# Optimization experiments

Measured on AMD Instinct MI355X. Metric: run time of the kernel, lower is better.

The kernel has to match this reference:

```python
"""Hybrid bidirectional encoder trunk: DEPTH layers of a Hymba-style parallel-head-group block.

Per layer (pre-RMSNorm everywhere, plain residual adds):
  x = x + 1/2 * SwiGLU_1(RMSNorm(x))                       (macaron first half-step FFN)
  h = RMSNorm(x); [q|k|v|u] = h @ W_in                    (one combined input projection)
  a = windowed GQA(q,k,v) over |i-j|<=128 with per-head sink logit and shared T5 relative bias
  s = GLU(GELU(S5_fwd(u) + S5_bwd(u) + D*u))               (bidirectional complex-diagonal MIMO SSM)
  x = x + concat(RMSNorm(a), RMSNorm(s)) @ W_out          (one output projection)
  x = x + 1/2 * SwiGLU_2(RMSNorm(x))                       (macaron second half-step FFN)
Final RMSNorm.
Input x: (BATCH, SEQ, D_MODEL) float32. Output: (BATCH, SEQ, D_MODEL).
"""
import math
import jax, jax.numpy as jnp
from jax import lax

D_MODEL = 1024
BATCH = 8
SEQ = 4096
DEPTH = 4

D_MIX = D_MODEL
N_HEADS = 8
N_KV_HEADS = 2
HEAD_DIM = 64
D_ATTN = N_HEADS * HEAD_DIM
D_KV = N_KV_HEADS * HEAD_DIM
D_SSM = D_MIX - D_ATTN
SSM_GROUP = 16
N_SSM_GROUPS = D_SSM // SSM_GROUP
SSM_STATE = 64
N_DIR = 2
WINDOW = 128
BLOCK = 128
N_BUCKETS = 32
MAX_DISTANCE = 128
D_FF = 2816
D_IN = D_ATTN + 2 * D_KV + D_SSM
EPS = 1e-6
NEG_INF = -1e30


def rms_norm(x, g):
    xf = x.astype(jnp.float32)
    y = xf * lax.rsqrt(jnp.mean(xf * xf, axis=-1, keepdims=True) + EPS)
    return (y * g.astype(jnp.float32)).astype(x.dtype)


def swiglu(x, w_gate, w_up, w_down):
    return (jax.nn.silu(x @ w_gate) * (x @ w_up)) @ w_down


def t5_bucket(rel):
    """Bidirectional T5 bucket of rel = key_pos - query_pos (int32 array)."""
    half = N_BUCKETS // 2
    max_exact = half // 2
    ret = jnp.where(rel > 0, half, 0)
    n = jnp.abs(rel)
    nf = jnp.maximum(n, 1).astype(jnp.float32)
    large = max_exact + (jnp.log(nf / max_exact) / math.log(MAX_DISTANCE / max_exact)
                         * (half - max_exact)).astype(jnp.int32)
    large = jnp.minimum(large, half - 1)
    return ret + jnp.where(n < max_exact, n, large)


def banded_attention(q, k, v, sink, bias):
    """q: (B,L,H,Dh); k,v: (B,L,KV,Dh); sink: (H,); bias: (H,BLOCK,3*BLOCK). Returns (B,L,D_ATTN)."""
    b, l = q.shape[0], q.shape[1]
    nb = l // BLOCK
    grp = N_HEADS // N_KV_HEADS
    qb = q.reshape(b, nb, BLOCK, N_KV_HEADS, grp, HEAD_DIM)

    def windows(t):
        tb = t.reshape(b, nb, BLOCK, N_KV_HEADS, HEAD_DIM)
        pad = jnp.pad(tb, ((0, 0), (1, 1), (0, 0), (0, 0), (0, 0)))
        return jnp.concatenate([pad[:, :-2], pad[:, 1:-1], pad[:, 2:]], axis=2)

    kw, vw = windows(k), windows(v)
    s = jnp.einsum('bnqkgd,bnskd->bnkgqs', qb, kw).astype(jnp.float32) * (HEAD_DIM ** -0.5)
    s = s + bias.astype(jnp.float32).reshape(N_KV_HEADS, grp, BLOCK, 3 * BLOCK)
    qpos = jnp.arange(BLOCK)[:, None]
    kpos = jnp.arange(3 * BLOCK)[None, :] - BLOCK
    in_band = jnp.abs(kpos - qpos) <= WINDOW
    kabs = jnp.arange(nb)[:, None] * BLOCK + kpos
    k_valid = (kabs >= 0) & (kabs < l)
    mask = in_band[None] & k_valid[:, None, :]
    s = jnp.where(mask[None, :, None, None], s, NEG_INF)
    sink_b = sink.astype(jnp.float32).reshape(N_KV_HEADS, grp, 1, 1)
    m = jnp.maximum(jnp.max(s, axis=-1, keepdims=True), sink_b)
    p = jnp.exp(s - m)
    denom = jnp.sum(p, axis=-1, keepdims=True) + jnp.exp(sink_b - m)
    p = (p / denom).astype(v.dtype)
    o = jnp.einsum('bnkgqs,bnskd->bnqkgd', p, vw)
    return o.reshape(b, l, D_ATTN)


def _scan_combine(e1, e2):
    a1r, a1i, b1r, b1i = e1
    a2r, a2i, b2r, b2i = e2
    return (a2r * a1r - a2i * a1i,
            a2r * a1i + a2i * a1r,
            a2r * b1r - a2i * b1i + b2r,
            a2r * b1i + a2i * b1r + b2i)


def s5_direction(u, a_re, a_im, log_dt, b_re, b_im, c_re, c_im, reverse):
    """u: (B,L,G,H) f32; a: (G,P); log_dt: (G,); b: (G,P,H); c: (G,H,P). Returns Re(C state): (B,L,G,H)."""
    dt = jnp.exp(log_dt)[:, None]
    mag = jnp.exp(dt * a_re)
    ab_re = mag * jnp.cos(dt * a_im)
    ab_im = mag * jnp.sin(dt * a_im)
    den = a_re * a_re + a_im * a_im
    nr, ni = ab_re - 1.0, ab_im
    k_re = (nr * a_re + ni * a_im) / den
    k_im = (ni * a_re - nr * a_im) / den
    bb_re = k_re[..., None] * b_re - k_im[..., None] * b_im
    bb_im = k_re[..., None] * b_im + k_im[..., None] * b_re
    x_re = jnp.einsum('blgh,gph->blgp', u, bb_re)
    x_im = jnp.einsum('blgh,gph->blgp', u, bb_im)
    shape = x_re.shape
    elems = (jnp.broadcast_to(ab_re, shape), jnp.broadcast_to(ab_im, shape), x_re, x_im)
    _, _, s_re, s_im = lax.associative_scan(_scan_combine, elems, reverse=reverse, axis=1)
    return jnp.einsum('blgp,ghp->blgh', s_re, c_re) - jnp.einsum('blgp,ghp->blgh', s_im, c_im)


def s5_mixer(u, a_re, a_im, log_dt, b_re, b_im, c_re, c_im, d, w_glu, b_glu):
    """u: (B,L,D_SSM). Direction-stacked params have leading dim 2 (fwd, bwd). Returns (B,L,D_SSM)."""
    bsz, l = u.shape[0], u.shape[1]
    f32 = jnp.float32
    uf = u.astype(f32)
    ug = uf.reshape(bsz, l, N_SSM_GROUPS, SSM_GROUP)
    y = jnp.zeros_like(ug)
    for di, rev in ((0, False), (1, True)):
        y = y + s5_direction(ug, a_re[di].astype(f32), a_im[di].astype(f32), log_dt[di].astype(f32),
                             b_re[di].astype(f32), b_im[di].astype(f32),
                             c_re[di].astype(f32), c_im[di].astype(f32), rev)
    y = y.reshape(bsz, l, D_SSM) + d.astype(f32) * uf
    z = jax.nn.gelu(y)
    out = z * jax.nn.sigmoid(z @ w_glu.astype(f32) + b_glu.astype(f32))
    return out.astype(u.dtype)


def setup_inputs(seed: int = 0) -> dict:
    key = jax.random.key(seed)
    ks = iter(jax.random.split(key, 40))
    f32 = jnp.float32

    def nrm(shape, scale):
        return jax.random.normal(next(ks), shape, f32) * scale

    def gain(shape):
        return 1.0 + 0.02 * jax.random.normal(next(ks), shape, f32)

    L, D, G, P, H = DEPTH, D_MODEL, N_SSM_GROUPS, SSM_STATE, SSM_GROUP
    a_re_init = -0.5 * jnp.ones((L, N_DIR, G, P), f32)
    a_im_init = jnp.broadcast_to(jnp.pi * jnp.arange(P, dtype=f32), (L, N_DIR, G, P))
    return {
        "x": nrm((BATCH, SEQ, D), 1.0),
        "rel_bias_table": nrm((N_BUCKETS, N_HEADS), 0.5),
        "ffn1_norm": gain((L, D)),
        "ffn1_w_gate": nrm((L, D, D_FF), D ** -0.5),
        "ffn1_w_up": nrm((L, D, D_FF), D ** -0.5),
        "ffn1_w_down": nrm((L, D_FF, D), D_FF ** -0.5),
        "mix_norm": gain((L, D)),
        "w_in": nrm((L, D, D_IN), D ** -0.5),
        "attn_sink": nrm((L, N_HEADS), 0.5),
        "ssm_a_re": a_re_init - 0.02 * jnp.abs(jax.random.normal(next(ks), (L, N_DIR, G, P), f32)),
        "ssm_a_im": a_im_init + 0.01 * jax.random.normal(next(ks), (L, N_DIR, G, P), f32),
        "ssm_log_dt": jax.random.uniform(next(ks), (L, N_DIR, G), f32, math.log(1e-3), math.log(1e-1)),
        "ssm_b_re": nrm((L, N_DIR, G, P, H), (2.0 * H) ** -0.5),
        "ssm_b_im": nrm((L, N_DIR, G, P, H), (2.0 * H) ** -0.5),
        "ssm_c_re": nrm((L, N_DIR, G, H, P), (2.0 * P) ** -0.5),
        "ssm_c_im": nrm((L, N_DIR, G, H, P), (2.0 * P) ** -0.5),
        "ssm_d": nrm((L, D_SSM), 1.0),
        "ssm_w_glu": nrm((L, D_SSM, D_SSM), D_SSM ** -0.5),
        "ssm_b_glu": nrm((L, D_SSM), 0.01),
        "attn_out_norm": gain((L, D_ATTN)),
        "ssm_out_norm": gain((L, D_SSM)),
        "w_out": nrm((L, D_MIX, D), D_MIX ** -0.5),
        "ffn2_norm": gain((L, D)),
        "ffn2_w_gate": nrm((L, D, D_FF), D ** -0.5),
        "ffn2_w_up": nrm((L, D, D_FF), D ** -0.5),
        "ffn2_w_down": nrm((L, D_FF, D), D_FF ** -0.5),
        "final_norm": gain((D,)),
    }


def reference(x, rel_bias_table, ffn1_norm, ffn1_w_gate, ffn1_w_up, ffn1_w_down, mix_norm, w_in,
              attn_sink, ssm_a_re, ssm_a_im, ssm_log_dt, ssm_b_re, ssm_b_im, ssm_c_re, ssm_c_im,
              ssm_d, ssm_w_glu, ssm_b_glu, attn_out_norm, ssm_out_norm, w_out, ffn2_norm,
              ffn2_w_gate, ffn2_w_up, ffn2_w_down, final_norm):
    bsz, l = x.shape[0], x.shape[1]
    rel = (jnp.arange(3 * BLOCK)[None, :] - BLOCK) - jnp.arange(BLOCK)[:, None]
    bias = jnp.transpose(rel_bias_table[t5_bucket(rel)], (2, 0, 1))
    split_pts = [D_ATTN, D_ATTN + D_KV, D_ATTN + 2 * D_KV]
    for i in range(DEPTH):
        x = x + 0.5 * swiglu(rms_norm(x, ffn1_norm[i]), ffn1_w_gate[i], ffn1_w_up[i], ffn1_w_down[i])
        h = rms_norm(x, mix_norm[i])
        proj = h @ w_in[i]
        q, k, v, u = jnp.split(proj, split_pts, axis=-1)
        attn = banded_attention(q.reshape(bsz, l, N_HEADS, HEAD_DIM),
                                k.reshape(bsz, l, N_KV_HEADS, HEAD_DIM),
                                v.reshape(bsz, l, N_KV_HEADS, HEAD_DIM),
                                attn_sink[i], bias)
        ssm = s5_mixer(u, ssm_a_re[i], ssm_a_im[i], ssm_log_dt[i], ssm_b_re[i], ssm_b_im[i],
                       ssm_c_re[i], ssm_c_im[i], ssm_d[i], ssm_w_glu[i], ssm_b_glu[i])
        mixed = jnp.concatenate([rms_norm(attn, attn_out_norm[i]), rms_norm(ssm, ssm_out_norm[i])], axis=-1)
        x = x + mixed @ w_out[i]
        x = x + 0.5 * swiglu(rms_norm(x, ffn2_norm[i]), ffn2_w_gate[i], ffn2_w_up[i], ffn2_w_down[i])
    return rms_norm(x, final_norm)
```

## Files before the change

kernel.hip:

```cpp
#include <hip/hip_runtime.h>
#include <hip/hip_cooperative_groups.h>
#include <cstdio>
#include <cstdint>
namespace cg = cooperative_groups;
namespace pg8 {
#define PG8_LAS __attribute__((address_space(3)))
typedef unsigned short bf16_t;
typedef short bf16x8 __attribute__((ext_vector_type(8)));
typedef float f32x4 __attribute__((ext_vector_type(4)));
typedef unsigned u32x4 __attribute__((ext_vector_type(4)));
constexpr int BM = 256, BK = 64, HALF = 128, HTB = HALF * BK * 2  , STAGE_BYTES = 8 * HTB, NXCD = 8, WGM = 8;

__host__ __device__ __forceinline__ int lds_byte(int r, int c) { const int st = (r >> 4) * 2 + (c >> 5), rr = r & 15, cc = c & 31, ob = rr * 64 + cc * 2; return st * 1024 + (ob ^ (((ob >> 9) & 1) << 5)); }
__host__ __device__ __forceinline__ void stage_rc(int b, int& R, int& C) { const int st = b / 1024, sb = b % 1024, swz = sb ^ (((sb >> 9) & 1) << 5); R = (st >> 1) * 16 + swz / 64; C = (st & 1) * 32 + (swz % 64) / 2; }
__host__ __device__ __forceinline__ int perm32(int rho) { const int n = rho >> 4, i = rho & 15; return 8 * (i >> 2) + 4 * n + (i & 3); }

struct Unit { int pm, pn; };
struct Gemm { const bf16_t* A; const bf16_t* Bt; int M, N, K; };

struct StaticOrder {
    int nM, nN, nwg, G, c;
    __host__ __device__ void init(int M, int N, int G_, int c_) { nM = M / BM; nN = N / BM; nwg = nM * nN; G = G_; c = c_; }
    __host__ __device__ bool next(int i, Unit& u) const {
        const long L = (long)i * G + c; if (L >= nwg) return false;
// ... 21 lines not shown
}
__device__ __forceinline__ float row_rstd8(const float* ssq2, int row, int fq) {
    const f32x2 v = *(const f32x2*)(ssq2 + ((size_t)(fq & 1) * 32768 + row) * 4 + 2 * (fq >> 1));
    float s = v[0] + v[1];
    s += __shfl_xor(s, 16); s += __shfl_xor(s, 32);
    return __builtin_amdgcn_rsqf(s * (1.0f / 512.0f) + RMS_EPS);
}

struct EpiSwiGLU {
    static constexpr bool PERM = true, AFTER_DRAIN = false, MIDK = false;
    bf16_t* H; const float* ssq;
    __device__ __forceinline__ void operator()(const f32x4 (&acc)[2][2][4][2], const Unit& u, int wr, int wc, int fr, int fq) const {
        const int row0 = u.pm * BM + wr * 64 + fr, hc = u.pn * 128 + wc * 32 + 8 * fq;
        float rsv[8];
#pragma unroll
        for (int i = 0; i < 8; ++i) rsv[i] = row_rstd16(ssq, row0 + (i >> 2) * HALF + (i & 3) * 16, fq);
#pragma unroll
        for (int ai = 0; ai < 2; ++ai)
#pragma unroll
            for (int m = 0; m < 4; ++m) {
                const int row = row0 + ai * HALF + m * 16;
                const float rs = rsv[ai * 4 + m];
                float o[8];
#pragma unroll
                for (int n = 0; n < 2; ++n)
#pragma unroll
                    for (int j = 0; j < 4; ++j) { const float g = acc[ai][0][m][n][j] * rs, up = acc[ai][1][m][n][j] * rs; o[4 * n + j] = g * fast_sigmoid(g) * up; }
                u32x4 w; w.x = cvt_pk_bf16(o[0], o[1]); w.y = cvt_pk_bf16(o[2], o[3]); w.z = cvt_pk_bf16(o[4], o[5]); w.w = cvt_pk_bf16(o[6], o[7]);
                *(u32x4*)(H + (size_t)row * 2816 + hc) = w;
            }
    }
};

template <bool ROWSCALE, bool FINAL, bool MIDK_ = false> struct EpiResid {
    static constexpr bool PERM = false, AFTER_DRAIN = false, MIDK = MIDK_;
    float* x; bf16_t* xb; float* ssq; const float* ssq2; float scale;
    __device__ __forceinline__ void mid(f32x4 (&acc)[2][2][4][2], const Unit& u, int wr, int wc, int fr, int fq) const {
        const int row0 = u.pm * BM + wr * 64 + fr;
#pragma unroll
        for (int ai = 0; ai < 2; ++ai) {
            float iv[4];
#pragma unroll
            for (int m = 0; m < 4; ++m) iv[m] = 1.0f / row_rstd8(ssq2, row0 + ai * HALF + m * 16, fq);
#pragma unroll
            for (int m = 0; m < 4; ++m)
#pragma unroll
                for (int bj = 0; bj < 2; ++bj)
#pragma unroll
                    for (int n = 0; n < 2; ++n) acc[ai][bj][m][n] *= iv[m];
            asm volatile("" ::: "memory");
        }
    }
    __device__ __forceinline__ void operator()(const f32x4 (&acc)[2][2][4][2], const Unit& u, int wr, int wc, int fr, int fq) const {
        const int row0 = u.pm * BM + wr * 64 + fr, col0 = u.pn * BM + wc * 32 + 4 * fq;
        float scv[8];
#pragma unroll
        for (int i = 0; i < 8; ++i) scv[i] = ROWSCALE ? row_rstd8(ssq2, row0 + (i >> 2) * HALF + (i & 3) * 16, fq) : scale;
#pragma unroll
        for (int ai = 0; ai < 2; ++ai) {
            f32x4 xv[4][2][2];
#pragma unroll
            for (int m = 0; m < 4; ++m)
#pragma unroll
                for (int bj = 0; bj < 2; ++bj)
#pragma unroll
                    for (int n = 0; n < 2; ++n) xv[m][bj][n] = *(const f32x4*)(x + (size_t)(row0 + ai * HALF + m * 16) * 1024 + col0 + bj * HALF + n * 16);
#pragma unroll
            for (int m = 0; m < 4; ++m) {
                const int row = row0 + ai * HALF + m * 16;
                const float sc = scv[ai * 4 + m];
                float ss = 0.f;
#pragma unroll
                for (int bj = 0; bj < 2; ++bj)
#pragma unroll
                    for (int n = 0; n < 2; ++n) {
                        const size_t off = (size_t)row * 1024 + col0 + bj * HALF + n * 16;
                        const f32x4 o = xv[m][bj][n] + acc[ai][bj][m][n] * sc;
                        *(f32x4*)(x + off) = o;
                        if (FINAL) { u32x2 w; w.x = cvt_pk_bf16(o[0], o[1]); w.y = cvt_pk_bf16(o[2], o[3]); *(u32x2*)(xb + off) = w;
                            ss += (o[0] * o[0] + o[1] * o[1]) + (o[2] * o[2] + o[3] * o[3]); }
                    }
                if (FINAL) { ss += __shfl_xor(ss, 16); ss += __shfl_xor(ss, 32); if (fq == 0) ssq[((size_t)u.pn * 32768 + row) * 4 + wc] = ss; }
            }
        }
    }
};

struct EpiProj {
    static constexpr bool PERM = true, AFTER_DRAIN = false, MIDK = false;
    bf16_t* proj; bf16_t* vT; const float* ssq;
    __device__ __forceinline__ void operator()(const f32x4 (&acc)[2][2][4][2], const Unit& u, int wr, int wc, int fr, int fq) const {
        const int row0 = u.pm * BM + wr * 64 + fr;
        float rsv[8];
#pragma unroll
        for (int i = 0; i < 8; ++i) rsv[i] = row_rstd16(ssq, row0 + (i >> 2) * HALF + (i & 3) * 16, fq);
#pragma unroll
        for (int ai = 0; ai < 2; ++ai)
#pragma unroll
            for (int m = 0; m < 4; ++m) {
                const int row = row0 + ai * HALF + m * 16;
                const float rs = rsv[ai * 4 + m];
#pragma unroll
                for (int bj = 0; bj < 2; ++bj) {
                    const f32x4 v0 = acc[ai][bj][m][0] * rs, v1 = acc[ai][bj][m][1] * rs;
                    u32x4 w; w.x = cvt_pk_bf16(v0[0], v0[1]); w.y = cvt_pk_bf16(v0[2], v0[3]); w.z = cvt_pk_bf16(v1[0], v1[1]); w.w = cvt_pk_bf16(v1[2], v1[3]);
                    if (u.pn == 2 && bj == 1) {
                        const int vc = wc * 32 + 8 * fq, b = row >> 12, t = row & 4095;
                        bf16_t* dst = vT + ((size_t)(b * 2 + (vc >> 6)) * 64 + (vc & 63)) * 4096 + t;
                        dst[0 * 4096] = (bf16_t)(w.x & 0xffffu); dst[1 * 4096] = (bf16_t)(w.x >> 16);
                        dst[2 * 4096] = (bf16_t)(w.y & 0xffffu); dst[3 * 4096] = (bf16_t)(w.y >> 16);
                        dst[4 * 4096] = (bf16_t)(w.z & 0xffffu); dst[5 * 4096] = (bf16_t)(w.z >> 16);
                        dst[6 * 4096] = (bf16_t)(w.w & 0xffffu); dst[7 * 4096] = (bf16_t)(w.w >> 16);
                    } else {
                        *(u32x4*)(proj + (size_t)row * 1280 + u.pn * BM + bj * HALF + wc * 32 + 8 * fq) = w;
                    }
// ... 65 lines not shown
#pragma unroll
    for (int a = 0; a < 2; ++a)
#pragma unroll
        for (int b = 0; b < 2; ++b)
#pragma unroll
            for (int m = 0; m < 4; ++m)
#pragma unroll
                for (int n = 0; n < 2; ++n) acc[a][b][m][n] = (f32x4){0.f, 0.f, 0.f, 0.f};
    bf16x8 At[4][2], B0[2][2], B1[2][2];
    const char* cA = (const char*)g.A + (size_t)cur.pm * tstep; const char* cB = (const char*)g.Bt + (size_t)cur.pn * tstep;
    S.a_ready(cur);
    if constexpr (SP2) {
        PG8_STAGE(PG8_SB(0, 0), cB, voffB); PG8_STAGE(PG8_SB(0, 1), cB + hstep, voffB); PG8_STAGE(PG8_SA(0, 0), cA, voffA); PG8_STAGE(PG8_SA(0, 1), cA + hstep, voffA);
        if (wr == 1) PG8_BAR;
        PG8_WAIT_V(2); PG8_BAR;
        PG8_STAGE(PG8_SB(1, 0), cB + kstep, voffB); PG8_STAGE(PG8_SA(1, 0), cA + kstep, voffA); PG8_STAGE(PG8_SB(1, 1), cB + hstep + kstep, voffB);
        PG8_WAIT_V(6); PG8_BAR;
    } else {
        PG8_STAGE(PG8_SB(0, 0), cB, voffB); PG8_STAGE(PG8_SA(0, 0), cA, voffA); PG8_STAGE(PG8_SB(0, 1), cB + hstep, voffB); PG8_STAGE(PG8_SA(0, 1), cA + hstep, voffA);
        if (wr == 1) PG8_BAR;
        PG8_WAIT_V(4); PG8_BAR;
        PG8_STAGE(PG8_SB(1, 0), cB + kstep, voffB); PG8_STAGE(PG8_SA(1, 0), cA + kstep, voffA); PG8_STAGE(PG8_SB(1, 1), cB + hstep + kstep, voffB);
        PG8_WAIT_V(6); PG8_BAR;
    }
    for (;;) {
        const bool has_next = S.next(ui + 1, nxt);
        const char* nA = has_next ? (const char*)g.A + (size_t)nxt.pm * tstep : cA; const char* nB = has_next ? (const char*)g.Bt + (size_t)nxt.pn * tstep : cB;
        for (int t = 0; t < nt; t += 2) {
            const bool last = (t == nt - 2);
            const char* a1 = cA + (size_t)(t + 1) * kstep;
            const char* a2 = last ? nA : cA + (size_t)(t + 2) * kstep; const char* b2 = last ? nB : cB + (size_t)(t + 2) * kstep;
            const char* a3 = a2 + kstep; const char* b3 = b2 + kstep;
            if (last && has_next) S.a_ready(nxt);
            if constexpr (Epi::MIDK) { if (t == (nt >> 1)) E.mid(acc, cur, wr, wc, fr, fq); }
            if constexpr (SP2) {
            PG8_LDB(B0, 0, 0); PG8_LDB(B1, 0, 1); PG8_SCHED; PG8_LDA(At, 0, 0); PG8_STAGE(PG8_SA(1, 1), a1 + hstep, voffA);
            PG8_WAIT_V(8); PG8_WAIT_L(0); PG8_BAR; PG8_MMA(0, 0, At, B0); PG8_MMA(0, 1, At, B1); PG8_BAR; PG8_SCHED;
            PG8_LDA(At, 0, 1); PG8_STAGE(PG8_SB(0, 0), b2, voffB); PG8_STAGE(PG8_SB(0, 1), b2 + hstep, voffB); PG8_STAGE(PG8_SA(0, 0), a2, voffA);
            PG8_WAIT_V(8); PG8_WAIT_L(0); PG8_BAR; PG8_MMA(1, 0, At, B0); PG8_MMA(1, 1, At, B1); PG8_BAR; PG8_SCHED;
            PG8_LDB(B0, 1, 0); PG8_LDB(B1, 1, 1); PG8_SCHED; PG8_LDA(At, 1, 0); PG8_STAGE(PG8_SA(0, 1), a2 + hstep, voffA);
            PG8_WAIT_V(8); PG8_WAIT_L(0); PG8_BAR; PG8_MMA(0, 0, At, B0); PG8_MMA(0, 1, At, B1); PG8_BAR; PG8_SCHED;
            PG8_LDA(At, 1, 1); PG8_STAGE(PG8_SB(1, 0), b3, voffB); PG8_STAGE(PG8_SB(1, 1), b3 + hstep, voffB); PG8_STAGE(PG8_SA(1, 0), a3, voffA);
            PG8_WAIT_V(8); PG8_WAIT_L(0); PG8_BAR; PG8_MMA(1, 0, At, B0); PG8_MMA(1, 1, At, B1); PG8_BAR; PG8_SCHED;
            } else {
            PG8_LDB(B0, 0, 0); PG8_SCHED; PG8_LDA(At, 0, 0); PG8_STAGE(PG8_SA(1, 1), a1 + hstep, voffA);
            PG8_WAIT_L(8); PG8_BAR; PG8_WAIT_L(0); PG8_MMA(0, 0, At, B0); PG8_BAR; PG8_SCHED;
            PG8_LDB(B1, 0, 1); PG8_STAGE(PG8_SB(0, 0), b2, voffB);
            PG8_BAR; PG8_WAIT_L(0); PG8_MMA(0, 1, At, B1); PG8_BAR;
            PG8_LDA(At, 0, 1); PG8_STAGE(PG8_SA(0, 0), a2, voffA);
            PG8_BAR; PG8_WAIT_L(0); PG8_MMA(1, 0, At, B0); PG8_BAR; PG8_SCHED;
            PG8_STAGE(PG8_SB(0, 1), b2 + hstep, voffB);
            PG8_WAIT_V(6); PG8_BAR; PG8_MMA(1, 1, At, B1); PG8_BAR;
            PG8_LDB(B0, 1, 0); PG8_SCHED; PG8_LDA(At, 1, 0); PG8_STAGE(PG8_SA(0, 1), a2 + hstep, voffA);
            PG8_WAIT_L(8); PG8_BAR; PG8_WAIT_L(0); PG8_MMA(0, 0, At, B0); PG8_BAR; PG8_SCHED;
            PG8_LDB(B1, 1, 1); PG8_STAGE(PG8_SB(1, 0), b3, voffB);
            PG8_BAR; PG8_WAIT_L(0); PG8_MMA(0, 1, At, B1); PG8_BAR;
            PG8_LDA(At, 1, 1); PG8_STAGE(PG8_SA(1, 0), a3, voffA);
            PG8_BAR; PG8_WAIT_L(0); PG8_MMA(1, 0, At, B0); PG8_BAR; PG8_SCHED;
            PG8_STAGE(PG8_SB(1, 1), b3 + hstep, voffB);
            PG8_WAIT_V(6); PG8_BAR; PG8_MMA(1, 1, At, B1); PG8_BAR;
            }
        }
        if constexpr (ALIGN_EPI) { if (wr == 0) PG8_BAR; }
        if constexpr (!Epi::AFTER_DRAIN) { E(acc, cur, wr, wc, fr, fq); S.done(cur); }
        if (!has_next) break;
#pragma unroll
        for (int a = 0; a < 2; ++a)
// ... 66 lines not shown

struct Args { const float* in[27]; float* out; unsigned char* ws; };
__device__ __forceinline__ const float* inptr(int k) {
    typedef const float* cfp;
    const __attribute__((address_space(4))) char* kp = (const __attribute__((address_space(4))) char*)__builtin_amdgcn_kernarg_segment_ptr();
    int off = k * 8; asm volatile("" : "+s"(off));
    return *(const __attribute__((address_space(4))) cfp*)(kp + off);
}
#define INP(k) inptr(k)
__device__ __forceinline__ unsigned char* kptr(int off0) {
    typedef unsigned char* ucp;
    const __attribute__((address_space(4))) char* kp = (const __attribute__((address_space(4))) char*)__builtin_amdgcn_kernarg_segment_ptr();
    int off = off0; asm volatile("" : "+s"(off));
    return *(const __attribute__((address_space(4))) ucp*)(kp + off);
}
#define WSPTR() kptr(224)
#define OUTPTR() ((float*)kptr(216))

__device__ __forceinline__ unsigned f2bf(float f) { unsigned u = __builtin_bit_cast(unsigned, f); return (u + 0x7fffu + ((u >> 16) & 1u)) >> 16; }
typedef __bf16 bf16x2_t __attribute__((ext_vector_type(2)));
__device__ __forceinline__ unsigned pk2(float lo, float hi) { const f32x2 v = {lo, hi}; return __builtin_bit_cast(unsigned, __builtin_convertvector(v, bf16x2_t)); }
__device__ __forceinline__ float bflo(unsigned w) { return __uint_as_float(w << 16); }
__device__ __forceinline__ float bfhi(unsigned w) { return __uint_as_float(w & 0xffff0000u); }
__device__ __forceinline__ float bf2f(bf16 v) { return __uint_as_float((unsigned)v << 16); }
#define LDS_FENCE() asm volatile("s_waitcnt lgkmcnt(0)" ::: "memory")
__device__ __forceinline__ float wave_sum(float v) {
#pragma unroll
    for (int o = 1; o < 64; o <<= 1) v += __shfl_xor(v, o);
    return v;
}
__device__ __forceinline__ int crow(int r, int hi) { return (r & 3) + 8 * (r >> 2) + 4 * hi; }

__device__ __forceinline__ void tr_item(const float* W, int ldw, int K, bf16* WT, int k0, int n0, int drow0, const float* gain, float cs, LAS float* scr, int lane) {
#pragma unroll 8
    for (int i = 0; i < 32; ++i) { const int kk = 2 * i + (lane >> 5); float v = W[(size_t)(k0 + kk) * ldw + n0 + (lane & 31)] * cs; if (gain) v *= gain[k0 + kk]; scr[kk * 33 + (lane & 31)] = v; }
    LDS_FENCE();
    const int c = lane & 7;
#pragma unroll
    for (int j = 0; j < 4; ++j) { const int n = (lane >> 3) + 8 * j; const LAS float* s = scr + (8 * c) * 33 + n;
        u32x4 o; o.x = pk2(s[0 * 33], s[1 * 33]); o.y = pk2(s[2 * 33], s[3 * 33]); o.z = pk2(s[4 * 33], s[5 * 33]); o.w = pk2(s[6 * 33], s[7 * 33]);
        *(u32x4*)(WT + (size_t)(drow0 + n) * K + k0 + 8 * c) = o; }
    LDS_FENCE();
}
__device__ __forceinline__ void sincos_rr(float th, float& s, float& c) {
    const float k = rintf(th * 0.6366197723675814f);
    float r = fmaf(-k, 1.5707963705062866f, th); r = fmaf(-k, -4.371138828673793e-8f, r);
    const float r2 = r * r;
    const float sp = r + r * r2 * (-1.6666667e-1f + r2 * (8.3333333e-3f + r2 * (-1.9841270e-4f + r2 * 2.7557319e-6f)));
    const float cp = 1.0f + r2 * (-0.5f + r2 * (4.1666667e-2f + r2 * (-1.3888889e-3f + r2 * 2.4801587e-5f)));
    const int q = ((int)k) & 3;
    s = (q == 0) ? sp : (q == 1) ? cp : (q == 2) ? -sp : -cp;
    c = (q == 0) ? cp : (q == 1) ? -sp : (q == 2) ? -cp : sp;
}
__device__ __forceinline__ void prologue(const Args& a, LAS unsigned char* lds, int G) {
    int tid_ = threadIdx.x; asm volatile("" : "+v"(tid_));
    const int tid = tid_, lane = tid & 63, wave = __builtin_amdgcn_readfirstlane(tid >> 6);
    LAS float* scr = (LAS float*)(lds + wave * 16384);
    const int gw = blockIdx.x * NWAVES + wave, NGW = G * NWAVES;
    constexpr int I_GU = 16 * 88, I_D = 44 * 32, I_IN = 16 * 40, I_GLU = 8 * 16, I_O = 8 * 32;
    constexpr int C1 = I_GU, C2 = C1 + I_GU, C3 = C2 + I_D, C4 = C3 + I_IN, C5 = C4 + I_GLU, C6 = C5 + I_O, C7 = C6 + I_O, C8 = C7 + I_GU, C9 = C8 + I_GU, C10 = C9 + I_D;
    for (int it = gw; it < NLAYER * C10; it += NGW) {
        const int l = it / C10; int r = it % C10;
        unsigned char* wl = WSPTR() + WS_W + (size_t)l * W_LAYER;
        const float* W; int ldw, K, nblk; bf16* WT; const float* gain = nullptr; int mode = 0;
        if (r < C1)       { W = INP(3) + (size_t)l * 1024 * 2816; ldw = 2816; K = 1024; nblk = 88; WT = (bf16*)(wl + W_GU1); gain = INP(2) + l * 1024; mode = 1; }
        else if (r < C2)  { r -= C1; W = INP(4) + (size_t)l * 1024 * 2816; ldw = 2816; K = 1024; nblk = 88; WT = (bf16*)(wl + W_GU1); gain = INP(2) + l * 1024; mode = 2; }
        else if (r < C3)  { r -= C2; W = INP(5) + (size_t)l * 2816 * 1024; ldw = 1024; K = 2816; nblk = 32; WT = (bf16*)(wl + W_D1); }
        else if (r < C4)  { r -= C3; W = INP(7) + (size_t)l * 1024 * 1280; ldw = 1280; K = 1024; nblk = 40; WT = (bf16*)(wl + W_IN); gain = INP(6) + l * 1024; mode = 3; }
        else if (r < C5)  { r -= C4; W = INP(17) + (size_t)l * 512 * 512; ldw = 512; K = 512; nblk = 16; WT = (bf16*)(wl + W_GLU); }
        else if (r < C6)  { r -= C5; W = INP(21) + (size_t)l * 1024 * 1024; ldw = 1024; K = 1024; nblk = 32; WT = (bf16*)(wl + W_OA); gain = INP(19) + l * 512; }
        else if (r < C7)  { r -= C6; W = INP(21) + (size_t)l * 1024 * 1024 + (size_t)512 * 1024; ldw = 1024; K = 1024; nblk = 32; WT = (bf16*)(wl + W_OA) + 512; gain = INP(20) + l * 512; }
        else if (r < C8)  { r -= C7; W = INP(23) + (size_t)l * 1024 * 2816; ldw = 2816; K = 1024; nblk = 88; WT = (bf16*)(wl + W_GU2); gain = INP(22) + l * 1024; mode = 1; }
        else if (r < C9)  { r -= C8; W = INP(24) + (size_t)l * 1024 * 2816; ldw = 2816; K = 1024; nblk = 88; WT = (bf16*)(wl + W_GU2); gain = INP(22) + l * 1024; mode = 2; }
        else              { r -= C9; W = INP(25) + (size_t)l * 2816 * 1024; ldw = 1024; K = 2816; nblk = 32; WT = (bf16*)(wl + W_D2); }
        const int kb = r / nblk, nb = r % nblk, k0 = 64 * kb, n0 = 32 * nb;
        int drow0 = n0; float cs = 1.0f;
        if (mode == 1) drow0 = 256 * (n0 >> 7) + (n0 & 127);
        else if (mode == 2) drow0 = 256 * (n0 >> 7) + 128 + (n0 & 127);
        else if (mode == 3 && n0 < 512) cs = 0.125f * LOG2E;
        tr_item(W, ldw, K, WT, k0, n0, drow0, gain, cs, scr, lane);
    }
    {
        const float* x = INP(0); float* xo = OUTPTR(); bf16* xb = (bf16*)(WSPTR() + WS_XB); float* ssq = (float*)(WSPTR() + WS_SSQ);
        for (int m = gw; m < NT; m += NGW) {
            const f32x4* xr = (const f32x4*)(x + (size_t)m * DM) + lane; f32x4* orow = (f32x4*)(xo + (size_t)m * DM) + lane; u32x2* brow = (u32x2*)(xb + (size_t)m * DM) + lane;
            float s = 0.f;
#pragma unroll
            for (int j = 0; j < 4; ++j) { const f32x4 v = xr[64 * j]; orow[64 * j] = v; u32x2 w; w.x = pk2(v[0], v[1]); w.y = pk2(v[2], v[3]); brow[64 * j] = w; s += (v[0] * v[0] + v[1] * v[1]) + (v[2] * v[2] + v[3] * v[3]); }
            s = wave_sum(s);
            if (lane < 16) ssq[((size_t)(lane >> 2) * NT + m) * 4 + (lane & 3)] = (lane == 0) ? s : 0.f;
        }
    }
    {
        f32x2* AB = (f32x2*)(WSPTR() + WS_ABAR); f32x2* AP = (f32x2*)(WSPTR() + WS_APOW); bf16* BB = (bf16*)(WSPTR() + WS_BB); bf16* CC = (bf16*)(WSPTR() + WS_CC);
        for (int cb = gw; cb < NLAYER * 2 * 32; cb += NGW) {
            const int p = lane;
            const float dt = __expf(INP(11)[cb]);
            const float are = INP(9)[cb * 64 + p], aim = INP(10)[cb * 64 + p];
            const float mag = __expf(dt * are); float sn, cs; sincos_rr(dt * aim, sn, cs);
            const float abr = mag * cs, abi = mag * sn;
            const float den = are * are + aim * aim, nr = abr - 1.0f, ni = abi;
            const float kr = (nr * are + ni * aim) / den, ki = (ni * are - nr * aim) / den;
            AB[cb * 64 + p] = (f32x2){abr, abi};
            float pr = abr, pi = abi;
#pragma unroll
            for (int q = 0; q < 9; ++q) { const float t0 = pr * pr - pi * pi, t1 = 2.0f * pr * pi; pr = t0; pi = t1; }
            AP[cb * 64 + p] = (f32x2){pr, pi};
            scr[2 * p] = kr; scr[2 * p + 1] = ki;
            LDS_FENCE();
            const float* bre = INP(12) + (size_t)cb * 64 * 16; const float* bim = INP(13) + (size_t)cb * 64 * 16;
            const float* cre = INP(14) + (size_t)cb * 16 * 64; const float* cim = INP(15) + (size_t)cb * 16 * 64;
#pragma unroll
            for (int tile = 0; tile < 4; ++tile) {
                const int pp = 32 * (tile & 1) + (lane & 31); const float kr2 = scr[2 * pp], ki2 = scr[2 * pp + 1];
                unsigned w[4];
#pragma unroll
                for (int j2 = 0; j2 < 4; ++j2) { float v[2];
#pragma unroll
                    for (int e = 0; e < 2; ++e) { const int h = 8 * (lane >> 5) + 2 * j2 + e; const float br = bre[pp * 16 + h], bi = bim[pp * 16 + h];
                        v[e] = (tile >> 1) ? (kr2 * bi + ki2 * br) : (kr2 * br - ki2 * bi); }
                    w[j2] = pk2(v[0], v[1]); }
// ... 195 lines not shown
    const int tid = tid_, lane = tid & 63, wave = __builtin_amdgcn_readfirstlane(tid >> 6);
    LAS unsigned* XS = (LAS unsigned*)(lds + 16384 + wave * (32 * XS_STRIDE * 4));
    const bf16* proj = (const bf16*)(WSPTR() + WS_PROJ); bf16* zbuf = (bf16*)(WSPTR() + WS_Z);
    const f32x2* AB = (const f32x2*)(WSPTR() + WS_ABAR); const f32x2* AP = (const f32x2*)(WSPTR() + WS_APOW); const f32x2* SE = (const f32x2*)(WSPTR() + WS_SEGE);
    const int gw = blockIdx.x * NWAVES + wave, NGW = G * NWAVES;
    (void)gw; (void)NGW;
    for (int wg = blockIdx.x; wg < 256; wg += G) {
        const int wt = wg * 8 + wave, g = (wg & 3) * 8 + wave, seg = (wg >> 2) & 7, b = wg >> 5;
        const int rowbase = b * SEQ + seg * 512;
        f32x4* ysc = (f32x4*)(WSPTR() + WS_YSCR) + (size_t)wt * (16 * 2 * 64);
        {
            const int cb = (layer * 2 + 1) * 32 + g;
            const f32x2 ab = AB[cb * 64 + lane], ap = AP[cb * 64 + lane];
            const f32x2* se = SE + ((size_t)((b * 32 + g) * 2 + 1) * 8) * 64 + lane;
            float sr = 0.f, si = 0.f;
            for (int k = 7; k > seg && !DIAG_NOCARRY; --k) { const f32x2 e = se[k * 64]; const float nr = ap[0] * sr - ap[1] * si + e[0], ni = ap[0] * si + ap[1] * sr + e[1]; sr = nr; si = ni; }
            ssm_pass<true, 1>(proj, rowbase, g, (const bf16x8*)(WSPTR() + WS_BB) + (size_t)cb * 256, (const bf16x8*)(WSPTR() + WS_CC) + (size_t)cb * 256, ab[0], ab[1], sr, si, XS, lane, ysc, nullptr, nullptr);
        }
        {
            const int cb = (layer * 2 + 0) * 32 + g;
            const f32x2 ab = AB[cb * 64 + lane], ap = AP[cb * 64 + lane];
            const f32x2* se = SE + ((size_t)((b * 32 + g) * 2 + 0) * 8) * 64 + lane;
            float sr = 0.f, si = 0.f;
            for (int k = 0; k < seg && !DIAG_NOCARRY; ++k) { const f32x2 e = se[k * 64]; const float nr = ap[0] * sr - ap[1] * si + e[0], ni = ap[0] * si + ap[1] * sr + e[1]; sr = nr; si = ni; }
            ssm_pass<false, 2>(proj, rowbase, g, (const bf16x8*)(WSPTR() + WS_BB) + (size_t)cb * 256, (const bf16x8*)(WSPTR() + WS_CC) + (size_t)cb * 256, ab[0], ab[1], sr, si, XS, lane, ysc, INP(16) + layer * 512, zbuf);
        }
    }
}

__device__ __forceinline__ void final_norm(const Args& a, int G) {
    int tid_ = threadIdx.x; asm volatile("" : "+v"(tid_));
    const int tid = tid_, lane = tid & 63, wave = __builtin_amdgcn_readfirstlane(tid >> 6);
    const int gw = blockIdx.x * NWAVES + wave, NGW = G * NWAVES;
    const float* ssq = (const float*)(WSPTR() + WS_SSQ); const f32x4* gn = (const f32x4*)INP(26) + lane;
    f32x4 gv[4];
#pragma unroll
    for (int j = 0; j < 4; ++j) gv[j] = gn[64 * j];
    for (int m = gw; m < NT; m += NGW) {
        float s = (lane < 16) ? ssq[((size_t)(lane >> 2) * NT + m) * 4 + (lane & 3)] : 0.f; s = wave_sum(s);
        const float rs = __builtin_amdgcn_rsqf(s * (1.0f / 1024.0f) + 1e-6f);
        f32x4* orow = (f32x4*)(OUTPTR() + (size_t)m * DM) + lane;
#pragma unroll
        for (int j = 0; j < 4; ++j) { const f32x4 v = orow[64 * j]; orow[64 * j] = v * rs * gv[j]; }
    }
}

#define XB_TMO      128
#define XB_XCNT(j)  (256  + 64 * (j))
#define XB_XSUB(j)  (1280 + 64 * (j))
#define XB_XGEN(j)  (2304 + 64 * (j))
#define XB_TOP      3328
#define XB_TOPGEN   3392
#define XCD_BAR_WORDS 3456
#define XB_SPIN_CAP (1u << 18)

__device__ __forceinline__ unsigned xb_ld(unsigned* p)              { return __hip_atomic_load(p, __ATOMIC_RELAXED, __HIP_MEMORY_SCOPE_AGENT); }
__device__ __forceinline__ unsigned xb_add(unsigned* p, unsigned v) { return __hip_atomic_fetch_add(p, v, __ATOMIC_RELAXED, __HIP_MEMORY_SCOPE_AGENT); }
__device__ __forceinline__ unsigned xb_xcc_id() { return (unsigned)__builtin_amdgcn_s_getreg((3 << 11) | 20) & 0xFu; }
#define XB_SPIN(cond, bar) do { unsigned _sp = 0; while (cond) { __builtin_amdgcn_s_sleep(1); \
    if ((++_sp & 255u) == 0u) { if (xb_ld(&(bar)[XB_TMO])) break; if (_sp > XB_SPIN_CAP) { atomicAdd(&(bar)[XB_TMO], 1u); break; } } } } while (0)

struct XcdBarrier {
    unsigned* bar; unsigned x;
    volatile LAS unsigned* st;
};

__device__ __forceinline__ XcdBarrier xcd_barrier_post(unsigned* bar, volatile LAS unsigned* st) {
    XcdBarrier b; b.bar = bar; b.x = xb_xcc_id(); b.st = st;
    if (threadIdx.x == 0) (void)xb_add(&bar[XB_XCNT(b.x)], 1u);
    return b;
}
__device__ __forceinline__ void xcd_barrier_complete(unsigned* bar, unsigned x, unsigned& nloc, unsigned& nx) {
    const unsigned G = gridDim.x * gridDim.y * gridDim.z;
    unsigned sum, cnt, mine, sp = 0u;
    for (;;) {
        sum = 0u; cnt = 0u; mine = 0u;
// ... 39 lines not shown
__global__ void __launch_bounds__(NTHREADS, 2) hymba_fwd(Args a) {
    extern __shared__ __attribute__((aligned(16))) unsigned char lds_raw[];
    LAS unsigned char* lds = (LAS unsigned char*)lds_raw;
    cg::grid_group grid = cg::this_grid();
    const int G = gridDim.x, bid = blockIdx.x;
    volatile LAS unsigned* misc = (volatile LAS unsigned*)(lds + LDS_BYTES - 64);
    if (threadIdx.x < 16) misc[threadIdx.x] = 0u;
    __syncthreads();
    (void)xcd_barrier_post((unsigned*)(WSPTR() + WS_CTL), misc);
    grid.sync();
#define ws WSPTR()
#define xf OUTPTR()
#define xb ((pg8::bf16_t*)(WSPTR() + WS_XB))
#define ssq ((float*)(WSPTR() + WS_SSQ))
#define ssq2 ((float*)(WSPTR() + WS_SSQ2))
#define Hb ((pg8::bf16_t*)(WSPTR() + WS_H))
#define projb ((pg8::bf16_t*)(WSPTR() + WS_PROJ))
#define vTb ((pg8::bf16_t*)(WSPTR() + WS_VT))
#define mixb ((pg8::bf16_t*)(WSPTR() + WS_MIX))
#define zb ((pg8::bf16_t*)(WSPTR() + WS_Z))

    prologue(a, lds, G);
    GRID_SYNC();
    for (int st = 0; st < 2 * NLAYER; ++st) {
        const int layer = st >> 1, second = st & 1;
        const unsigned char* wl = ws + WS_W + (size_t)layer * W_LAYER;
        {
            pg8::Gemm g{xb, (const pg8::bf16_t*)(wl + (second ? W_GU2 : W_GU1)), NT, 2 * DFF, DM}; pg8::StaticOrder S; S.init(NT, 2 * DFF, G, bid);
            pg8::EpiSwiGLU E{Hb, ssq};
            for (int rep = 0; rep < 1 + DUP_G1; ++rep) {
            pg8::gemm_phase<pg8::EpiSwiGLU, pg8::StaticOrder, true, true>(lds, g, S, E);
            GRID_SYNC(); }
            pg8::Gemm g2{Hb, (const pg8::bf16_t*)(wl + (second ? W_D2 : W_D1)), NT, DM, DFF}; pg8::StaticOrder S2; S2.init(NT, DM, G, bid);
            pg8::EpiResid<false, true> E2{xf, xb, ssq, nullptr, 0.5f};
            pg8::gemm_phase<pg8::EpiResid<false, true>, pg8::StaticOrder, true, true>(lds, g2, S2, E2);
            GRID_SYNC();
        }
        if (!second && DIAG_MIXER) {
            {
                pg8::Gemm g{xb, (const pg8::bf16_t*)(wl + W_IN), NT, DIN, DM}; pg8::StaticOrder S; S.init(NT, DIN, G, bid);
                pg8::EpiProj E{projb, vTb, ssq};
                pg8::gemm_phase<pg8::EpiProj, pg8::StaticOrder, true, true>(lds, g, S, E);
                GRID_SYNC();
            }
            for (int rep = 0; rep < N_P1; ++rep) ssm_p1(a, lds, layer, G);
            GRID_SYNC();
            for (int rep = 0; rep < N_P3; ++rep) ssm_p3(a, lds, layer, G);
            GRID_SYNC();
            {
                pg8::Gemm g{zb, (const pg8::bf16_t*)(wl + W_GLU), NT, 512, 512}; pg8::StaticOrder S; S.init(NT, 512, G, bid);
                pg8::EpiGlu E{zb, mixb, INP(18) + layer * 512, ssq2};
                pg8::gemm_phase<pg8::EpiGlu, pg8::StaticOrder, true, true>(lds, g, S, E);
                GRID_SYNC();
            }
            for (int rep = 0; rep < N_ATT; ++rep) attn_phase(a, lds, layer, G);
            GRID_SYNC();
            {
                pg8::Gemm g{mixb, (const pg8::bf16_t*)(wl + W_OA), NT, DM, 1024}; pg8::StaticOrder S; S.init(NT, DM, G, bid);
                pg8::EpiResid<true, true> E{xf, xb, ssq, ssq2, 1.0f};
                pg8::gemm_phase<pg8::EpiResid<true, true>, pg8::StaticOrder, true, true>(lds, g, S, E);
                GRID_SYNC();
            }
        }
    }
    final_norm(a, G);
}

#undef ws
#undef xf
#undef xb
#undef ssq
#undef ssq2
#undef Hb
#undef projb
#undef vTb
#undef mixb
#undef zb
extern "C" void kernel_launch(void* const* d_in, const int* in_sizes, int n_in, void* d_out, int out_size, void* d_ws, size_t ws_size, hipStream_t stream) {
    static int grid = 0;
    if (grid == 0) {
        if (n_in != 27 || out_size != NT * DM || ws_size < WS_END) { fprintf(stderr, "kernel_launch: unexpected shapes: n_in %d out %d ws %zu (need %zu)\n", n_in, out_size, ws_size, (size_t)WS_END); grid = -1; return; }
        int dev = 0, cus = 0, per_cu = 0;
        hipGetDevice(&dev); hipDeviceGetAttribute(&cus, hipDeviceAttributeMultiprocessorCount, dev);
        hipFuncSetAttribute((const void*)hymba_fwd, hipFuncAttributeMaxDynamicSharedMemorySize, LDS_BYTES);
        hipOccupancyMaxActiveBlocksPerMultiprocessor(&per_cu, (const void*)hymba_fwd, NTHREADS, LDS_BYTES);
        if (per_cu < 1) { fprintf(stderr, "kernel_launch: occupancy query says %d blocks per CU\n", per_cu); per_cu = 1; }
        (void)hipGetLastError();
        grid = cus * per_cu;
        fprintf(stderr, "kernel_launch: grid %d (%d CUs x %d)\n", grid, cus, per_cu);
    }
    if (grid < 0) return;
    if (hipMemsetAsync((char*)d_ws + WS_CTL, 0, CTL_BYTES, stream) != hipSuccess) { fprintf(stderr, "kernel_launch: memset of the barrier words failed\n"); return; }
    Args a{};
// ... 7 lines not shown
```

Baseline: 7.452 ms.

## Keep residual stream in bf16 only, dropping the fp32 residual copy

The residual stream is no longer stored as fp32 in the output buffer. Residual epilogues read and write only the bf16 copy (with the PERM column layout), and the final norm reads from bf16. The weight transpose preprocessing is also vectorised, with gains applied after the LDS read. This removes the fp32 residual read and write traffic in every residual GEMM epilogue, but rounding the residual to bf16 at every add adds accumulated numerical error.

```diff
diff --git a/kernel.hip b/kernel.hip
--- a/kernel.hip
+++ b/kernel.hip
@@ -77,55 +77,38 @@
     }
 };
 
-template <bool ROWSCALE, bool FINAL, bool MIDK_ = false> struct EpiResid {
-    static constexpr bool PERM = false, AFTER_DRAIN = false, MIDK = MIDK_;
-    float* x; bf16_t* xb; float* ssq; const float* ssq2; float scale;
-    __device__ __forceinline__ void mid(f32x4 (&acc)[2][2][4][2], const Unit& u, int wr, int wc, int fr, int fq) const {
-        const int row0 = u.pm * BM + wr * 64 + fr;
+template <bool ROWSCALE> struct EpiResid {
+    static constexpr bool PERM = true, AFTER_DRAIN = false, MIDK = false;
+    bf16_t* xb; float* ssq; const float* ssq2; float scale;
+    __device__ __forceinline__ void operator()(const f32x4 (&acc)[2][2][4][2], const Unit& u, int wr, int wc, int fr, int fq) const {
+        const int row0 = u.pm * BM + wr * 64 + fr, col0 = u.pn * BM + wc * 32 + 8 * fq;
+        float scv[8];
+#pragma unroll
+        for (int i = 0; i < 8; ++i) scv[i] = ROWSCALE ? row_rstd8(ssq2, row0 + (i >> 2) * HALF + (i & 3) * 16, fq) : scale;
 #pragma unroll
         for (int ai = 0; ai < 2; ++ai) {
-            float iv[4];
-#pragma unroll
-            for (int m = 0; m < 4; ++m) iv[m] = 1.0f / row_rstd8(ssq2, row0 + ai * HALF + m * 16, fq);
+            u32x4 xv[4][2];
 #pragma unroll
             for (int m = 0; m < 4; ++m)
 #pragma unroll
-                for (int bj = 0; bj < 2; ++bj)
-#pragma unroll
-                    for (int n = 0; n < 2; ++n) acc[ai][bj][m][n] *= iv[m];
-            asm volatile("" ::: "memory");
-        }
-    }
-    __device__ __forceinline__ void operator()(const f32x4 (&acc)[2][2][4][2], const Unit& u, int wr, int wc, int fr, int fq) const {
-        const int row0 = u.pm * BM + wr * 64 + fr, col0 = u.pn * BM + wc * 32 + 4 * fq;
-        float scv[8];
-#pragma unroll
-        for (int i = 0; i < 8; ++i) scv[i] = ROWSCALE ? row_rstd8(ssq2, row0 + (i >> 2) * HALF + (i & 3) * 16, fq) : scale;
-#pragma unroll
-        for (int ai = 0; ai < 2; ++ai) {
-            f32x4 xv[4][2][2];
-#pragma unroll
-            for (int m = 0; m < 4; ++m)
-#pragma unroll
-                for (int bj = 0; bj < 2; ++bj)
-#pragma unroll
-                    for (int n = 0; n < 2; ++n) xv[m][bj][n] = *(const f32x4*)(x + (size_t)(row0 + ai * HALF + m * 16) * 1024 + col0 + bj * HALF + n * 16);
+                for (int bj = 0; bj < 2; ++bj) xv[m][bj] = *(const u32x4*)(xb + (size_t)(row0 + ai * HALF + m * 16) * 1024 + col0 + bj * HALF);
 #pragma unroll
             for (int m = 0; m < 4; ++m) {
                 const int row = row0 + ai * HALF + m * 16;
                 const float sc = scv[ai * 4 + m];
                 float ss = 0.f;
 #pragma unroll
-                for (int bj = 0; bj < 2; ++bj)
-#pragma unroll
-                    for (int n = 0; n < 2; ++n) {
-                        const size_t off = (size_t)row * 1024 + col0 + bj * HALF + n * 16;
-                        const f32x4 o = xv[m][bj][n] + acc[ai][bj][m][n] * sc;
-                        *(f32x4*)(x + off) = o;
-                        if (FINAL) { u32x2 w; w.x = cvt_pk_bf16(o[0], o[1]); w.y = cvt_pk_bf16(o[2], o[3]); *(u32x2*)(xb + off) = w;
-                            ss += (o[0] * o[0] + o[1] * o[1]) + (o[2] * o[2] + o[3] * o[3]); }
-                    }
-                if (FINAL) { ss += __shfl_xor(ss, 16); ss += __shfl_xor(ss, 32); if (fq == 0) ssq[((size_t)u.pn * 32768 + row) * 4 + wc] = ss; }
+                for (int bj = 0; bj < 2; ++bj) {
+                    const u32x4 xw = xv[m][bj]; const f32x4 a0 = acc[ai][bj][m][0] * sc, a1 = acc[ai][bj][m][1] * sc;
+                    float o[8];
+                    o[0] = bf_lo(xw.x) + a0[0]; o[1] = bf_hi(xw.x) + a0[1]; o[2] = bf_lo(xw.y) + a0[2]; o[3] = bf_hi(xw.y) + a0[3];
+                    o[4] = bf_lo(xw.z) + a1[0]; o[5] = bf_hi(xw.z) + a1[1]; o[6] = bf_lo(xw.w) + a1[2]; o[7] = bf_hi(xw.w) + a1[3];
+#pragma unroll
+                    for (int j = 0; j < 8; ++j) ss += o[j] * o[j];
+                    u32x4 w; w.x = cvt_pk_bf16(o[0], o[1]); w.y = cvt_pk_bf16(o[2], o[3]); w.z = cvt_pk_bf16(o[4], o[5]); w.w = cvt_pk_bf16(o[6], o[7]);
+                    *(u32x4*)(xb + (size_t)row * 1024 + col0 + bj * HALF) = w;
+                }
+                ss += __shfl_xor(ss, 16); ss += __shfl_xor(ss, 32); if (fq == 0) ssq[((size_t)u.pn * 32768 + row) * 4 + wc] = ss;
             }
         }
     }
@@ -257,7 +240,6 @@
             const char* a2 = last ? nA : cA + (size_t)(t + 2) * kstep; const char* b2 = last ? nB : cB + (size_t)(t + 2) * kstep;
             const char* a3 = a2 + kstep; const char* b3 = b2 + kstep;
             if (last && has_next) S.a_ready(nxt);
-            if constexpr (Epi::MIDK) { if (t == (nt >> 1)) E.mid(acc, cur, wr, wc, fr, fq); }
             if constexpr (SP2) {
             PG8_LDB(B0, 0, 0); PG8_LDB(B1, 0, 1); PG8_SCHED; PG8_LDA(At, 0, 0); PG8_STAGE(PG8_SA(1, 1), a1 + hstep, voffA);
             PG8_WAIT_V(8); PG8_WAIT_L(0); PG8_BAR; PG8_MMA(0, 0, At, B0); PG8_MMA(0, 1, At, B1); PG8_BAR; PG8_SCHED;
@@ -390,13 +372,19 @@
 __device__ __forceinline__ int crow(int r, int hi) { return (r & 3) + 8 * (r >> 2) + 4 * hi; }
 
 __device__ __forceinline__ void tr_item(const float* W, int ldw, int K, bf16* WT, int k0, int n0, int drow0, const float* gain, float cs, LAS float* scr, int lane) {
-#pragma unroll 8
-    for (int i = 0; i < 32; ++i) { const int kk = 2 * i + (lane >> 5); float v = W[(size_t)(k0 + kk) * ldw + n0 + (lane & 31)] * cs; if (gain) v *= gain[k0 + kk]; scr[kk * 33 + (lane & 31)] = v; }
+    const int r = lane >> 3, q = lane & 7;
+    f32x4 v[8];
+#pragma unroll
+    for (int i = 0; i < 8; ++i) v[i] = *(const f32x4*)(W + (size_t)(k0 + 8 * i + r) * ldw + n0 + 4 * q);
+#pragma unroll
+    for (int i = 0; i < 8; ++i) { LAS float* s = scr + (8 * i + r) * 33 + 4 * q; s[0] = v[i][0]; s[1] = v[i][1]; s[2] = v[i][2]; s[3] = v[i][3]; }
+    const int c = lane & 7;
+    f32x4 g0 = (f32x4){cs, cs, cs, cs}, g1 = g0;
+    if (gain) { g0 = *(const f32x4*)(gain + k0 + 8 * c) * cs; g1 = *(const f32x4*)(gain + k0 + 8 * c + 4) * cs; }
     LDS_FENCE();
-    const int c = lane & 7;
 #pragma unroll
     for (int j = 0; j < 4; ++j) { const int n = (lane >> 3) + 8 * j; const LAS float* s = scr + (8 * c) * 33 + n;
-        u32x4 o; o.x = pk2(s[0 * 33], s[1 * 33]); o.y = pk2(s[2 * 33], s[3 * 33]); o.z = pk2(s[4 * 33], s[5 * 33]); o.w = pk2(s[6 * 33], s[7 * 33]);
+        u32x4 o; o.x = pk2(s[0 * 33] * g0[0], s[1 * 33] * g0[1]); o.y = pk2(s[2 * 33] * g0[2], s[3 * 33] * g0[3]); o.z = pk2(s[4 * 33] * g1[0], s[5 * 33] * g1[1]); o.w = pk2(s[6 * 33] * g1[2], s[7 * 33] * g1[3]);
         *(u32x4*)(WT + (size_t)(drow0 + n) * K + k0 + 8 * c) = o; }
     LDS_FENCE();
 }
@@ -439,12 +427,12 @@
         tr_item(W, ldw, K, WT, k0, n0, drow0, gain, cs, scr, lane);
     }
     {
-        const float* x = INP(0); float* xo = OUTPTR(); bf16* xb = (bf16*)(WSPTR() + WS_XB); float* ssq = (float*)(WSPTR() + WS_SSQ);
+        const float* x = INP(0); bf16* xb = (bf16*)(WSPTR() + WS_XB); float* ssq = (float*)(WSPTR() + WS_SSQ);
         for (int m = gw; m < NT; m += NGW) {
-            const f32x4* xr = (const f32x4*)(x + (size_t)m * DM) + lane; f32x4* orow = (f32x4*)(xo + (size_t)m * DM) + lane; u32x2* brow = (u32x2*)(xb + (size_t)m * DM) + lane;
+            const f32x4* xr = (const f32x4*)(x + (size_t)m * DM) + lane; u32x2* brow = (u32x2*)(xb + (size_t)m * DM) + lane;
             float s = 0.f;
 #pragma unroll
-            for (int j = 0; j < 4; ++j) { const f32x4 v = xr[64 * j]; orow[64 * j] = v; u32x2 w; w.x = pk2(v[0], v[1]); w.y = pk2(v[2], v[3]); brow[64 * j] = w; s += (v[0] * v[0] + v[1] * v[1]) + (v[2] * v[2] + v[3] * v[3]); }
+            for (int j = 0; j < 4; ++j) { const f32x4 v = xr[64 * j]; u32x2 w; w.x = pk2(v[0], v[1]); w.y = pk2(v[2], v[3]); brow[64 * j] = w; s += (v[0] * v[0] + v[1] * v[1]) + (v[2] * v[2] + v[3] * v[3]); }
             s = wave_sum(s);
             if (lane < 16) ssq[((size_t)(lane >> 2) * NT + m) * 4 + (lane & 3)] = (lane == 0) ? s : 0.f;
         }
@@ -706,16 +694,19 @@
     int tid_ = threadIdx.x; asm volatile("" : "+v"(tid_));
     const int tid = tid_, lane = tid & 63, wave = __builtin_amdgcn_readfirstlane(tid >> 6);
     const int gw = blockIdx.x * NWAVES + wave, NGW = G * NWAVES;
-    const float* ssq = (const float*)(WSPTR() + WS_SSQ); const f32x4* gn = (const f32x4*)INP(26) + lane;
-    f32x4 gv[4];
-#pragma unroll
-    for (int j = 0; j < 4; ++j) gv[j] = gn[64 * j];
+    const float* ssq = (const float*)(WSPTR() + WS_SSQ); const bf16* xb = (const bf16*)(WSPTR() + WS_XB); float* out = OUTPTR();
+    const f32x4* gn = (const f32x4*)INP(26) + 2 * lane;
+    f32x4 gv[2][2];
+#pragma unroll
+    for (int j = 0; j < 2; ++j) { gv[j][0] = gn[128 * j]; gv[j][1] = gn[128 * j + 1]; }
     for (int m = gw; m < NT; m += NGW) {
         float s = (lane < 16) ? ssq[((size_t)(lane >> 2) * NT + m) * 4 + (lane & 3)] : 0.f; s = wave_sum(s);
         const float rs = __builtin_amdgcn_rsqf(s * (1.0f / 1024.0f) + 1e-6f);
-        f32x4* orow = (f32x4*)(OUTPTR() + (size_t)m * DM) + lane;
-#pragma unroll
-        for (int j = 0; j < 4; ++j) { const f32x4 v = orow[64 * j]; orow[64 * j] = v * rs * gv[j]; }
+        const u32x4* xr = (const u32x4*)(xb + (size_t)m * DM) + lane; f32x4* orow = (f32x4*)(out + (size_t)m * DM) + 2 * lane;
+#pragma unroll
+        for (int j = 0; j < 2; ++j) { const u32x4 w = xr[64 * j];
+            orow[128 * j] = (f32x4){bflo(w.x), bfhi(w.x), bflo(w.y), bfhi(w.y)} * rs * gv[j][0];
+            orow[128 * j + 1] = (f32x4){bflo(w.z), bfhi(w.z), bflo(w.w), bfhi(w.w)} * rs * gv[j][1]; }
     }
 }
 
@@ -821,8 +812,8 @@
             pg8::gemm_phase<pg8::EpiSwiGLU, pg8::StaticOrder, true, true>(lds, g, S, E);
             GRID_SYNC(); }
             pg8::Gemm g2{Hb, (const pg8::bf16_t*)(wl + (second ? W_D2 : W_D1)), NT, DM, DFF}; pg8::StaticOrder S2; S2.init(NT, DM, G, bid);
-            pg8::EpiResid<false, true> E2{xf, xb, ssq, nullptr, 0.5f};
-            pg8::gemm_phase<pg8::EpiResid<false, true>, pg8::StaticOrder, true, true>(lds, g2, S2, E2);
+            pg8::EpiResid<false> E2{xb, ssq, nullptr, 0.5f};
+            pg8::gemm_phase<pg8::EpiResid<false>, pg8::StaticOrder, true, true>(lds, g2, S2, E2);
             GRID_SYNC();
         }
         if (!second && DIAG_MIXER) {
@@ -846,8 +837,8 @@
             GRID_SYNC();
             {
                 pg8::Gemm g{mixb, (const pg8::bf16_t*)(wl + W_OA), NT, DM, 1024}; pg8::StaticOrder S; S.init(NT, DM, G, bid);
-                pg8::EpiResid<true, true> E{xf, xb, ssq, ssq2, 1.0f};
-                pg8::gemm_phase<pg8::EpiResid<true, true>, pg8::StaticOrder, true, true>(lds, g, S, E);
+                pg8::EpiResid<true> E{xb, ssq, ssq2, 1.0f};
+                pg8::gemm_phase<pg8::EpiResid<true>, pg8::StaticOrder, true, true>(lds, g, S, E);
                 GRID_SYNC();
             }
         }
```

Result: faster. 6.508 ms (-12.7%).
